# Kernel optimization log

Measured on AMD Instinct MI355X. Metric: run time of the kernel, lower is better.

Reference implementation:

```python
import math
import jax, jax.numpy as jnp
from jax import lax

D_MODEL = 1024
BATCH = 2
SEQ = 8192
DEPTH = 2

N_EVEN = (DEPTH + 1) // 2
N_ODD = DEPTH // 2

SSD_HEADS = 16
SSD_HEAD_DIM = 64
SSD_INNER = SSD_HEADS * SSD_HEAD_DIM
SSD_GROUPS = 2
SSD_STATE = 128
SSD_CHUNK = 128
SSD_CONV_DIM = SSD_INNER + 2 * SSD_GROUPS * SSD_STATE
CONV_WIDTH = 4
LRU_HEADS = 16
LRU_WIDTH = D_MODEL
LRU_BLOCK = LRU_WIDTH // LRU_HEADS
LRU_C = 8.0
IN_SPLITS = (SSD_INNER,
             SSD_INNER + SSD_CONV_DIM,
             SSD_INNER + SSD_CONV_DIM + SSD_HEADS,
             SSD_INNER + SSD_CONV_DIM + SSD_HEADS + LRU_WIDTH)
IN_COLS = IN_SPLITS[-1] + LRU_WIDTH
MIX_WIDTH = SSD_INNER + LRU_WIDTH
DIFF_HEADS = 8
DIFF_HEAD_DIM = 64
ROPE_DIM = DIFF_HEAD_DIM // 4
ROPE_THETA = 500000.0
Q_BLOCK = 128
D_FF = 4 * D_MODEL
ALPHA = (2 * DEPTH) ** 0.25
BETA = (8 * DEPTH) ** -0.25
EPS = 1e-5


def layer_norm(x, g, b):
    xf = x.astype(jnp.float32)
    mu = jnp.mean(xf, axis=-1, keepdims=True)
    var = jnp.mean(jnp.square(xf - mu), axis=-1, keepdims=True)
    return ((xf - mu) * lax.rsqrt(var + EPS)).astype(x.dtype) * g + b


def rms_normalize(x):
    xf = x.astype(jnp.float32)
    return (xf * lax.rsqrt(jnp.mean(jnp.square(xf), axis=-1, keepdims=True) + EPS)).astype(x.dtype)


def causal_conv(x, w, b):
    y = lax.conv_general_dilated(x, w[:, None, :], window_strides=(1,),
                                 padding=[(CONV_WIDTH - 1, 0)],
                                 dimension_numbers=('NWC', 'WIO', 'NWC'),
                                 feature_group_count=x.shape[-1])
    return y + b


def ssd_chunked(x, dt, a, bmat, cmat):
    bsz, s, h, p = x.shape
    g, n = bmat.shape[-2], bmat.shape[-1]
    r = h // g
    nc, l = s // SSD_CHUNK, SSD_CHUNK
    xdt = (x * dt[..., None]).reshape(bsz, nc, l, g, r, p)
    adt = (dt * a).reshape(bsz, nc, l, g, r).transpose(0, 3, 4, 1, 2)
    bc = bmat.reshape(bsz, nc, l, g, n)
    cc = cmat.reshape(bsz, nc, l, g, n)
    a_cum = jnp.cumsum(adt, axis=-1)
    causal = jnp.tril(jnp.ones((l, l), dtype=bool))
    seg = a_cum[..., :, None] - a_cum[..., None, :]
    decay = jnp.exp(jnp.where(causal, seg, -jnp.inf))
    cb = jnp.einsum('bclgn,bcsgn->bgcls', cc, bc)
    y_diag = jnp.einsum('bgcls,bgrcls,bcsgrp->bclgrp', cb, decay, xdt)
    decay_states = jnp.exp(a_cum[..., -1:] - a_cum)
    states = jnp.einsum('bcsgn,bgrcs,bcsgrp->bcgrpn', bc, decay_states, xdt)
    chunk_decay = jnp.exp(a_cum[..., -1])

    def step(hs, inp):
        st, dec = inp
        return dec[..., None, None] * hs + st, hs

    h0 = jnp.zeros(states.shape[:1] + states.shape[2:], states.dtype)
    _, prev = lax.scan(step, h0, (jnp.moveaxis(states, 1, 0), jnp.moveaxis(chunk_decay, 3, 0)))
    prev = jnp.moveaxis(prev, 0, 1)
    y_off = jnp.einsum('bclgn,bcgrpn,bgrcl->bclgrp', cc, prev, jnp.exp(a_cum))
    return (y_diag + y_off).reshape(bsz, s, h, p)


def rg_lru(x, w_a, b_a, w_x, b_x, lam):
    bsz, s, _ = x.shape
    xb = x.reshape(bsz, s, LRU_HEADS, LRU_BLOCK)
    r = jax.nn.sigmoid(jnp.einsum('bshi,hij->bshj', xb, w_a) + b_a).reshape(bsz, s, LRU_WIDTH)
    i = jax.nn.sigmoid(jnp.einsum('bshi,hij->bshj', xb, w_x) + b_x).reshape(bsz, s, LRU_WIDTH)
    log_a = (-LRU_C * r * jax.nn.softplus(-lam)).astype(jnp.float32)
    a = jnp.exp(log_a)
    mult = jnp.sqrt(jnp.maximum(-jnp.expm1(2.0 * log_a), 0.0))
    u = mult * (i * x).astype(jnp.float32)

    def combine(c1, c2):
        a1, b1 = c1
        a2, b2 = c2
        return a1 * a2, a2 * b1 + b2

    _, hs = lax.associative_scan(combine, (a, u), axis=1)
    return hs.astype(x.dtype)


def ssd_lru_mixer(x, w_in, ssm_conv_w, ssm_conv_b, dt_bias, a_log, d_skip, ssm_norm_w,
                  lru_conv_w, lru_conv_b, lru_w_a, lru_b_a, lru_w_x, lru_b_x, lru_lambda, w_out):
    bsz, s, _ = x.shape
    proj = x @ w_in
    z, xbc, dt_raw, gate_lru, x_lru = jnp.split(proj, IN_SPLITS, axis=-1)
    xbc = jax.nn.silu(causal_conv(xbc, ssm_conv_w, ssm_conv_b))
    xs, bm, cm = jnp.split(xbc, (SSD_INNER, SSD_INNER + SSD_GROUPS * SSD_STATE), axis=-1)
    dt = jax.nn.softplus(dt_raw + dt_bias)
    a = -jnp.exp(a_log)
    xh = xs.reshape(bsz, s, SSD_HEADS, SSD_HEAD_DIM)
    y = ssd_chunked(xh, dt, a, bm.reshape(bsz, s, SSD_GROUPS, SSD_STATE),
                    cm.reshape(bsz, s, SSD_GROUPS, SSD_STATE))
    y = (y + d_skip[:, None] * xh).reshape(bsz, s, SSD_INNER) * jax.nn.silu(z)
    y_a = rms_normalize(y.reshape(bsz, s, SSD_GROUPS, SSD_INNER // SSD_GROUPS)).reshape(bsz, s, SSD_INNER) * ssm_norm_w
    xl = causal_conv(x_lru, lru_conv_w, lru_conv_b)
    y_b = rg_lru(xl, lru_w_a, lru_b_a, lru_w_x, lru_b_x, lru_lambda) * jax.nn.gelu(gate_lru)
    return jnp.concatenate([y_a, y_b], axis=-1) @ w_out


def partial_rope(t, cos, sin):
    half = ROPE_DIM // 2
    t1, t2, rest = t[..., :half], t[..., half:ROPE_DIM], t[..., ROPE_DIM:]
    return jnp.concatenate([t1 * cos - t2 * sin, t2 * cos + t1 * sin, rest], axis=-1)


def diff_attention(x, positions, w_qkv, lq1, lk1, lq2, lk2, subln_w, w_out, lambda_init):
    bsz, s, _ = x.shape
    q, k, v = jnp.split(x @ w_qkv, 3, axis=-1)
    q = q.reshape(bsz, s, DIFF_HEADS, 2, DIFF_HEAD_DIM)
    k = k.reshape(bsz, s, DIFF_HEADS, 2, DIFF_HEAD_DIM)
    v = v.reshape(bsz, s, DIFF_HEADS, 2 * DIFF_HEAD_DIM)
    inv_freq = ROPE_THETA ** (-jnp.arange(0, ROPE_DIM, 2, dtype=jnp.float32) / ROPE_DIM)
    ang = positions.astype(jnp.float32)[..., None] * inv_freq
    cos = jnp.cos(ang)[:, :, None, None, :].astype(x.dtype)
    sin = jnp.sin(ang)[:, :, None, None, :].astype(x.dtype)
    q = partial_rope(q, cos, sin) * (DIFF_HEAD_DIM ** -0.5)
    k = partial_rope(k, cos, sin)
    lam = (jnp.exp(jnp.sum(lq1.astype(jnp.float32) * lk1.astype(jnp.float32)))
           - jnp.exp(jnp.sum(lq2.astype(jnp.float32) * lk2.astype(jnp.float32))) + lambda_init)
    nb = s // Q_BLOCK
    qb = q.reshape(bsz, nb, Q_BLOCK, DIFF_HEADS, 2, DIFF_HEAD_DIM).transpose(1, 0, 2, 3, 4, 5)
    key_pos = jnp.arange(s)

    def attend(args):
        qblk, start = args
        sc = jnp.einsum('bqhcd,bkhcd->bhcqk', qblk, k).astype(jnp.float32)
        qpos = start + jnp.arange(Q_BLOCK)
        sc = jnp.where(key_pos[None, :] <= qpos[:, None], sc, -jnp.inf)
        p = jax.nn.softmax(sc, axis=-1)
        attn = p[:, :, 0] - lam * p[:, :, 1]
        return jnp.einsum('bhqk,bkhe->bqhe', attn.astype(v.dtype), v)

    o = lax.map(attend, (qb, jnp.arange(nb) * Q_BLOCK))
    o = o.transpose(1, 0, 2, 3, 4).reshape(bsz, s, DIFF_HEADS, 2 * DIFF_HEAD_DIM)
    o = rms_normalize(o) * subln_w * (1.0 - lambda_init)
    return o.reshape(bsz, s, DIFF_HEADS * 2 * DIFF_HEAD_DIM) @ w_out


def sq_relu_mlp(x, w1, w2):
    return jnp.square(jax.nn.relu(x @ w1)) @ w2


def setup_inputs(seed: int = 0) -> dict:
    key = jax.random.key(seed)
    ks = jax.random.split(key, 40)

    def nrm(k, shape, scale):
        return jax.random.normal(k, shape, jnp.float32) * scale

    x = jax.random.normal(ks[0], (BATCH, SEQ, D_MODEL), jnp.float32)
    positions = jnp.broadcast_to(jnp.arange(SEQ, dtype=jnp.int32), (BATCH, SEQ))
    dt0 = jnp.exp(jax.random.uniform(ks[4], (N_EVEN, SSD_HEADS), jnp.float32,
                                     math.log(1e-3), math.log(1e-1)))
    lru_p = jax.random.uniform(ks[14], (N_EVEN, LRU_WIDTH), jnp.float32, 0.9, 0.999) ** (1.0 / LRU_C)
    return {
        "x": x,
        "positions": positions,
        "ssm_w_in": nrm(ks[1], (N_EVEN, D_MODEL, IN_COLS), D_MODEL ** -0.5),
        "ssm_conv_w": nrm(ks[2], (N_EVEN, CONV_WIDTH, SSD_CONV_DIM), CONV_WIDTH ** -0.5),
        "ssm_conv_b": nrm(ks[3], (N_EVEN, SSD_CONV_DIM), 0.02),
        "ssm_dt_bias": dt0 + jnp.log(-jnp.expm1(-dt0)),
        "ssm_a_log": jnp.log(jax.random.uniform(ks[5], (N_EVEN, SSD_HEADS), jnp.float32, 1.0, 16.0)),
        "ssm_d": 1.0 + nrm(ks[6], (N_EVEN, SSD_HEADS), 0.02),
        "ssm_norm_w": 1.0 + nrm(ks[7], (N_EVEN, SSD_INNER), 0.02),
        "lru_conv_w": nrm(ks[8], (N_EVEN, CONV_WIDTH, LRU_WIDTH), CONV_WIDTH ** -0.5),
        "lru_conv_b": nrm(ks[9], (N_EVEN, LRU_WIDTH), 0.02),
        "lru_w_a": nrm(ks[10], (N_EVEN, LRU_HEADS, LRU_BLOCK, LRU_BLOCK), LRU_BLOCK ** -0.5),
        "lru_b_a": nrm(ks[11], (N_EVEN, LRU_HEADS, LRU_BLOCK), 0.02),
        "lru_w_x": nrm(ks[12], (N_EVEN, LRU_HEADS, LRU_BLOCK, LRU_BLOCK), LRU_BLOCK ** -0.5),
        "lru_b_x": nrm(ks[13], (N_EVEN, LRU_HEADS, LRU_BLOCK), 0.02),
        "lru_lambda": jnp.log(lru_p) - jnp.log1p(-lru_p),
        "mix_w_out": nrm(ks[15], (N_EVEN, MIX_WIDTH, D_MODEL), BETA * MIX_WIDTH ** -0.5),
        "attn_w_qkv": nrm(ks[16], (N_ODD, D_MODEL, 3 * DIFF_HEADS * 2 * DIFF_HEAD_DIM), D_MODEL ** -0.5),
        "attn_lq1": nrm(ks[17], (N_ODD, DIFF_HEAD_DIM), 0.1),
        "attn_lk1": nrm(ks[18], (N_ODD, DIFF_HEAD_DIM), 0.1),
        "attn_lq2": nrm(ks[19], (N_ODD, DIFF_HEAD_DIM), 0.1),
        "attn_lk2": nrm(ks[20], (N_ODD, DIFF_HEAD_DIM), 0.1),
        "attn_subln_w": 1.0 + nrm(ks[21], (N_ODD, 2 * DIFF_HEAD_DIM), 0.02),
        "attn_w_out": nrm(ks[22], (N_ODD, DIFF_HEADS * 2 * DIFF_HEAD_DIM, D_MODEL),
                          BETA * (DIFF_HEADS * 2 * DIFF_HEAD_DIM) ** -0.5),
        "ln1_g": 1.0 + nrm(ks[23], (DEPTH, D_MODEL), 0.02),
        "ln1_b": nrm(ks[24], (DEPTH, D_MODEL), 0.02),
        "ff_w1": nrm(ks[25], (DEPTH, D_MODEL, D_FF), D_MODEL ** -0.5),
        "ff_w2": nrm(ks[26], (DEPTH, D_FF, D_MODEL), BETA * D_FF ** -0.5),
        "ln2_g": 1.0 + nrm(ks[27], (DEPTH, D_MODEL), 0.02),
        "ln2_b": nrm(ks[28], (DEPTH, D_MODEL), 0.02),
    }


def reference(x, positions, ssm_w_in, ssm_conv_w, ssm_conv_b, ssm_dt_bias, ssm_a_log, ssm_d,
              ssm_norm_w, lru_conv_w, lru_conv_b, lru_w_a, lru_b_a, lru_w_x, lru_b_x, lru_lambda,
              mix_w_out, attn_w_qkv, attn_lq1, attn_lk1, attn_lq2, attn_lk2, attn_subln_w,
              attn_w_out, ln1_g, ln1_b, ff_w1, ff_w2, ln2_g, ln2_b):
    for layer in range(DEPTH):
        i = layer // 2
        if layer % 2 == 0:
            mix = ssd_lru_mixer(x, ssm_w_in[i], ssm_conv_w[i], ssm_conv_b[i], ssm_dt_bias[i],
                                ssm_a_log[i], ssm_d[i], ssm_norm_w[i], lru_conv_w[i], lru_conv_b[i],
# ... rest of the reference not shown
```

## Files before the change

kernel.hip:

```cpp
#include <hip/hip_runtime.h>
#include <hip/hip_cooperative_groups.h>
#include <cstdio>
#include <cstdint>
#include <cmath>
namespace cg = cooperative_groups;
namespace pg8 {
#define PG8_LAS __attribute__((address_space(3)))
typedef unsigned short bf16_t;
typedef short bf16x8 __attribute__((ext_vector_type(8)));
typedef float f32x4 __attribute__((ext_vector_type(4)));
typedef unsigned u32x4 __attribute__((ext_vector_type(4)));
constexpr int BM = 256, BK = 64, HALF = 128, HTB = HALF * BK * 2  , STAGE_BYTES = 8 * HTB, NXCD = 8, WGM = 8;

__host__ __device__ __forceinline__ int lds_byte(int r, int c) { const int st = (r >> 4) * 2 + (c >> 5), rr = r & 15, cc = c & 31, ob = rr * 64 + cc * 2; return st * 1024 + (ob ^ (((ob >> 9) & 1) << 5)); }
__host__ __device__ __forceinline__ void stage_rc(int b, int& R, int& C) { const int st = b / 1024, sb = b % 1024, swz = sb ^ (((sb >> 9) & 1) << 5); R = (st >> 1) * 16 + swz / 64; C = (st & 1) * 32 + (swz % 64) / 2; }
__host__ __device__ __forceinline__ int perm32(int rho) { const int n = rho >> 4, i = rho & 15; return 8 * (i >> 2) + 4 * n + (i & 3); }

struct Unit { int pm, pn; };
struct Gemm { const bf16_t* A; const bf16_t* Bt; int M, N, K; };

struct StaticOrder {
    int nM, nN, nwg, G, c;
    __host__ __device__ void init(int M, int N, int G_, int c_) { nM = M / BM; nN = N / BM; nwg = nM * nN; G = G_; c = c_; }
    __host__ __device__ bool next(int i, Unit& u) const {
// ... 123 lines not shown
#undef PG8_LDB
#undef PG8_MMA
#undef PG8_WAIT_V
#undef PG8_WAIT_L
#undef PG8_BAR
#undef PG8_SCHED
}
}

typedef unsigned short u16;
typedef short bf16x8 __attribute__((ext_vector_type(8)));
typedef short bf16x4 __attribute__((ext_vector_type(4)));
typedef float f32x4 __attribute__((ext_vector_type(4)));
typedef float f32x2 __attribute__((ext_vector_type(2)));
typedef float f32x16 __attribute__((ext_vector_type(16)));
typedef unsigned u32x4 __attribute__((ext_vector_type(4)));
typedef unsigned u32x2 __attribute__((ext_vector_type(2)));

constexpr int SEQ = 8192, NB = 2, T = NB * SEQ, D = 1024, FF = 4096;
constexpr int NIN = 4864;
constexpr int IN_COLS = 4624;
constexpr float ALPHA = 1.41421356237f, LN_EPS = 1e-5f;
constexpr float LAMBDA_INIT = 0.35550906759f;
constexpr float QSCALE = 0.125f * 1.4426950408889634f;
constexpr size_t MiB = 1u << 20;
constexpr size_t WS_WIN = 0;
constexpr size_t WS_WOUT = WS_WIN + (size_t)NIN * D * 2;
constexpr size_t WS_W1 = WS_WOUT + (size_t)D * 2048 * 2;
constexpr size_t WS_W2 = WS_W1 + 2 * (size_t)FF * D * 2;
constexpr size_t WS_WQKV = WS_W2 + 2 * (size_t)FF * D * 2;
constexpr size_t WS_WAO = WS_WQKV + (size_t)3072 * D * 2;
constexpr size_t WS_WEND = WS_WAO + (size_t)D * D * 2;
static_assert(WS_WEND <= 54 * MiB, "weights");
constexpr size_t WS_DT = 54 * MiB;
constexpr size_t WS_ROPE = 55 * MiB;
constexpr size_t WS_CDEC = 56 * MiB;
constexpr size_t WS_LCA = 56 * MiB + 65536;
constexpr size_t WS_LCH = WS_LCA + 524288;
constexpr size_t WS_ZG = 58 * MiB;
constexpr size_t WS_XBC = 122 * MiB;
constexpr size_t WS_XL = 170 * MiB;
constexpr size_t WS_XB = 202 * MiB;
constexpr size_t WS_END = 234 * MiB;
constexpr size_t WS_H = 58 * MiB;
constexpr size_t WS_QK = 58 * MiB;
constexpr size_t WS_VT = 122 * MiB;
constexpr size_t WS_O = 154 * MiB;
constexpr size_t WS_BAR = 57 * MiB + 524288;
static_assert(WS_LCH + 524288 <= WS_BAR && WS_BAR + 16384 <= WS_ZG, "misc map");
constexpr int LDS_BYTES = 147456, MISC_OFF = 131072;

struct Params { const float* in[30]; float* out; unsigned char* ws; };

__device__ __forceinline__ unsigned f2bf(float f) { unsigned u = __builtin_bit_cast(unsigned, f); return (u + 0x7fffu + ((u >> 16) & 1u)) >> 16; }
__device__ __forceinline__ unsigned pk2(float lo, float hi) { return f2bf(lo) | (f2bf(hi) << 16); }
__device__ __forceinline__ float bf2f(unsigned v) { return __builtin_bit_cast(float, v << 16); }
__device__ __forceinline__ float bflo(unsigned w) { return __builtin_bit_cast(float, w << 16); }
__device__ __forceinline__ float bfhi(unsigned w) { return __builtin_bit_cast(float, w & 0xffff0000u); }
__device__ __forceinline__ int crow(int r, int hi) { return (r & 3) + 8 * (r >> 2) + 4 * hi; }
__device__ __forceinline__ f32x16 mfma32(bf16x8 a, bf16x8 b, f32x16 c) { return __builtin_amdgcn_mfma_f32_32x32x16_bf16(a, b, c, 0, 0, 0); }
__device__ __forceinline__ float softplusf(float x) { return x > 20.f ? x : log1pf(expf(x)); }
__device__ __forceinline__ float sigmoidf(float x) { return 1.f / (1.f + expf(-x)); }
__device__ __forceinline__ float fexp(float x) { return __builtin_amdgcn_exp2f(x * 1.4426950408889634f); }
__device__ __forceinline__ int opaque_tid() { int t = threadIdx.x; asm volatile("" : "+v"(t)); return t; }
__device__ __forceinline__ f32x16 zero16() { f32x16 z; for (int i = 0; i < 16; ++i) z[i] = 0.f; return z; }

template <int MODE> struct Epi {
    static constexpr bool PERM = true, AFTER_DRAIN = false;
    u16* o0; u16* o1; u16* o2; float* f0; const float* base; int ldc;
    __device__ __forceinline__ void operator()(const pg8::f32x4 (&acc)[2][2][4][2], const pg8::Unit& u, int wr, int wc, int fr, int fq) const {
#pragma unroll
        for (int ai = 0; ai < 2; ++ai)
#pragma unroll
            for (int m = 0; m < 4; ++m) {
                const int row = u.pm * 256 + ai * 128 + wr * 64 + m * 16 + fr;
#pragma unroll
                for (int bj = 0; bj < 2; ++bj) {
                    const int col0 = u.pn * 256 + bj * 128 + wc * 32 + 8 * fq;
                    f32x4 v0 = acc[ai][bj][m][0], v1 = acc[ai][bj][m][1];
                    if (MODE == 0) {
                        u16* dst;
                        if (u.pn < 8) dst = o0 + (size_t)row * 2048 + col0;
                        else if (u.pn < 14) dst = o1 + (size_t)row * 1536 + (col0 - 2048);
                        else if (u.pn < 18) dst = o2 + (size_t)row * 1024 + (col0 - 3584);
                        else { if (col0 < 4624) { float* d = f0 + (size_t)row * 16 + (col0 - 4608); *(f32x4*)d = v0; *(f32x4*)(d + 4) = v1; } continue; }
                        u32x4 w; w.x = pk2(v0[0], v0[1]); w.y = pk2(v0[2], v0[3]); w.z = pk2(v1[0], v1[1]); w.w = pk2(v1[2], v1[3]);
                        *(u32x4*)dst = w;
                    } else if (MODE == 1) {
                        const float* bs = base + (size_t)row * 1024 + col0; float* o = f0 + (size_t)row * 1024 + col0;
                        const f32x4 b0 = *(const f32x4*)bs, b1 = *(const f32x4*)(bs + 4);
                        *(f32x4*)o = b0 * ALPHA + v0; *(f32x4*)(o + 4) = b1 * ALPHA + v1;
                    } else if (MODE == 2) {
#pragma unroll
                        for (int i = 0; i < 4; ++i) { float a = fmaxf(v0[i], 0.f), b = fmaxf(v1[i], 0.f); v0[i] = a * a; v1[i] = b * b; }
                        u32x4 w; w.x = pk2(v0[0], v0[1]); w.y = pk2(v0[2], v0[3]); w.z = pk2(v1[0], v1[1]); w.w = pk2(v1[2], v1[3]);
                        *(u32x4*)(o0 + (size_t)row * ldc + col0) = w;
                    } else if (MODE == 3) {
                        if ((wc & 1) == 0) {
                            f32x4 p0, p1;
#pragma unroll
                            for (int i = 0; i < 4; ++i) { p0[i] = __shfl_xor(v0[i], 16); p1[i] = __shfl_xor(v1[i], 16); }
                            if (fq < 2) {
                                const float* rp = base + (size_t)row * 16;
                                const f32x4 c0 = *(const f32x4*)rp, c1 = *(const f32x4*)(rp + 4), s0 = *(const f32x4*)(rp + 8), s1 = *(const f32x4*)(rp + 12);
                                if (fq == 0) { v0 = v0 * c0 - p0 * s0; v1 = v1 * c1 - p1 * s1; }
                                else { v0 = v0 * c0 + p0 * s0; v1 = v1 * c1 + p1 * s1; }
                            }
                        }
                        if (col0 < 1024) { v0 = v0 * QSCALE; v1 = v1 * QSCALE; }
                        u32x4 w; w.x = pk2(v0[0], v0[1]); w.y = pk2(v0[2], v0[3]); w.z = pk2(v1[0], v1[1]); w.w = pk2(v1[2], v1[3]);
                        *(u32x4*)(o0 + (size_t)row * 2048 + col0) = w;
                    } else {
                        u32x4 w; w.x = pk2(v0[0], v0[1]); w.y = pk2(v0[2], v0[3]); w.z = pk2(v1[0], v1[1]); w.w = pk2(v1[2], v1[3]);
                        *(u32x4*)(o0 + (size_t)row * ldc + col0) = w;
                    }
// ... 66 lines not shown
    const int gw = blockIdx.x * 8 + wave, NGW = gridDim.x * 8;
    unsigned char* ws = P.ws;
    constexpr int I_IN = (D / 64) * (NIN / 32), I_OUT = (2048 / 64) * (D / 32), I_1 = (D / 64) * (FF / 32), I_2 = (FF / 64) * (D / 32), I_QKV = (D / 64) * (3072 / 32), I_AO = (D / 64) * (D / 32);
    constexpr int NITEMS = I_IN + I_OUT + 2 * I_1 + 2 * I_2 + I_QKV + I_AO;
    for (int it = gw; it < NITEMS; it += NGW) {
        int r = it;
        if (r < I_IN) { transpose_item<true>(P.in[2], D, IN_COLS, NIN / 32, (u16*)(ws + WS_WIN), scr, r, lane); continue; } r -= I_IN;
        if (r < I_OUT) { transpose_item<false>(P.in[16], 2048, D, D / 32, (u16*)(ws + WS_WOUT), scr, r, lane); continue; } r -= I_OUT;
        if (r < I_1) { transpose_item<false>(P.in[26], D, FF, FF / 32, (u16*)(ws + WS_W1), scr, r, lane); continue; } r -= I_1;
        if (r < I_1) { transpose_item<false>(P.in[26] + (size_t)D * FF, D, FF, FF / 32, (u16*)(ws + WS_W1) + (size_t)FF * D, scr, r, lane); continue; } r -= I_1;
        if (r < I_2) { transpose_item<false>(P.in[27], FF, D, D / 32, (u16*)(ws + WS_W2), scr, r, lane); continue; } r -= I_2;
        if (r < I_2) { transpose_item<false>(P.in[27] + (size_t)D * FF, FF, D, D / 32, (u16*)(ws + WS_W2) + (size_t)FF * D, scr, r, lane); continue; } r -= I_2;
        if (r < I_QKV) { transpose_item<false>(P.in[17], D, 3072, 3072 / 32, (u16*)(ws + WS_WQKV), scr, r, lane); continue; } r -= I_QKV;
        transpose_item<false>(P.in[23], D, D, D / 32, (u16*)(ws + WS_WAO), scr, r, lane);
    }
    for (int m = gw; m < T; m += NGW) {
        const f32x4* xr = (const f32x4*)(P.in[0] + (size_t)m * D) + lane; u32x2* o = (u32x2*)((u16*)(ws + WS_XB) + (size_t)m * D) + lane;
#pragma unroll
        for (int j = 0; j < 4; ++j) { const f32x4 x = xr[64 * j]; u32x2 w; w.x = pk2(x.x, x.y); w.y = pk2(x.z, x.w); o[64 * j] = w; }
    }
    const int* pos = (const int*)P.in[1]; float* rope = (float*)(ws + WS_ROPE);
    for (int e = blockIdx.x * 512 + tid; e < T * 8; e += gridDim.x * 512) {
        const int tok = e >> 3, i = e & 7;
        const float inv = powf(500000.0f, -(float)i * 0.125f);
        const float ang = (float)pos[tok] * inv;
        rope[tok * 16 + i] = cosf(ang); rope[tok * 16 + 8 + i] = sinf(ang);
    }
}

template <int NCH, int ROWS, bool SILU, bool TRANS>
__device__ __forceinline__ void conv_tile(const u16* src, int ld, int col0, const float* cw, const float* cb, int cld, size_t tokbase, int t0,
                                          unsigned char* dst, int RS, const float* rowscale, int tid) {
    static_assert(NCH * (128 / ROWS) == 512, "all 512 threads work");
    const int ch = tid % NCH, rg = tid / NCH, c0 = col0 + ch * 8;
    u32x4 in[ROWS + 3];
#pragma unroll
    for (int i = 0; i < ROWS + 3; ++i) { const int tr = t0 + rg * ROWS - 3 + i;
        if (tr >= 0) in[i] = *(const u32x4*)(src + (tokbase + tr) * ld + c0); else in[i] = (u32x4){0u, 0u, 0u, 0u}; }
    float out[ROWS][8];
#pragma unroll
    for (int hf = 0; hf < 2; ++hf) {
        f32x4 w[4];
#pragma unroll
        for (int k = 0; k < 4; ++k) w[k] = *(const f32x4*)(cw + (size_t)k * cld + c0 + 4 * hf);
        const f32x4 bias = *(const f32x4*)(cb + c0 + 4 * hf);
#pragma unroll
        for (int j = 0; j < ROWS; ++j) {
            const float rs = rowscale ? rowscale[rg * ROWS + j] : 1.f;
#pragma unroll
            for (int e = 0; e < 4; ++e) {
                float a = bias[e];
#pragma unroll
                for (int k = 0; k < 4; ++k) { const unsigned wd = in[j + k][2 * hf + (e >> 1)]; const float xv = (e & 1) ? bfhi(wd) : bflo(wd); a += w[k][e] * xv; }
                if (SILU) a = a / (1.f + expf(-a));
                out[j][4 * hf + e] = a * rs;
            }
        }
    }
    if (TRANS) {
#pragma unroll
        for (int e = 0; e < 8; ++e) {
            if (ROWS == 4) { u32x2 wv; wv.x = pk2(out[0][e], out[1][e]); wv.y = pk2(out[ROWS - 2][e], out[ROWS - 1][e]); *(u32x2*)(dst + (size_t)(ch * 8 + e) * RS + rg * 8) = wv; }
            else { *(unsigned*)(dst + (size_t)(ch * 8 + e) * RS + rg * 4) = pk2(out[0][e], out[1][e]); }
        }
    } else {
#pragma unroll
        for (int j = 0; j < ROWS; ++j) { u32x4 wv; wv.x = pk2(out[j][0], out[j][1]); wv.y = pk2(out[j][2], out[j][3]); wv.z = pk2(out[j][4], out[j][5]); wv.w = pk2(out[j][6], out[j][7]);
            *(u32x4*)(dst + (size_t)(rg * ROWS + j) * RS + ch * 16) = wv; }
    }
}

constexpr int R272 = 272;
__device__ __forceinline__ void ssd_dt_acum(const Params& P, float* s_dt, float* s_ac, int tok0, int g, int tid) {
    const float* dtraw = (const float*)(P.ws + WS_DT);
#pragma unroll
    for (int i = 0; i < 2; ++i) { const int idx = tid + 512 * i, hh = idx >> 7, l = idx & 127, hd = g * 8 + hh;
        s_dt[idx] = softplusf(dtraw[(size_t)(tok0 + l) * 16 + hd] + P.in[5][hd]); }
    __syncthreads();
#pragma unroll
    for (int i = 0; i < 2; ++i) { const int idx = tid + 512 * i, hh = idx >> 7, l = idx & 127, hd = g * 8 + hh;
        const float a = -expf(P.in[6][hd]); float s = 0.f;
        for (int q = 0; q <= l; ++q) s += s_dt[hh * 128 + q] * a;
        s_ac[idx] = s; }
    __syncthreads();
}

__device__ __forceinline__ void ssd_A_unit(const Params& P, unsigned char* lds, int b, int c, int g) {
    const int tid = opaque_tid(), lane = tid & 63, r32 = lane & 31, hi = lane >> 5, w = tid >> 6;
    unsigned char* BT = lds; unsigned char* XsT = lds + 34816;
    float* s_dt = (float*)(lds + 52224); float* s_ac = (float*)(lds + 56320); float* s_rs = (float*)(lds + 60416);
    const int tok0 = b * SEQ + c * 128;
    const u16* XBC = (const u16*)(P.ws + WS_XBC);
    ssd_dt_acum(P, s_dt, s_ac, tok0, g, tid);
    conv_tile<16, 4, true, true>(XBC, 1536, 1024 + g * 128, P.in[3], P.in[4], 1536, (size_t)b * SEQ, c * 128, BT, R272, nullptr, tid);
    for (int hh = 0; hh < 8; ++hh) {
        const int hd = g * 8 + hh;
        __syncthreads();
        if (tid < 128) s_rs[tid] = s_dt[hh * 128 + tid] * expf(s_ac[hh * 128 + 127] - s_ac[hh * 128 + tid]);
        __syncthreads();
        conv_tile<8, 2, true, true>(XBC, 1536, hd * 64, P.in[3], P.in[4], 1536, (size_t)b * SEQ, c * 128, XsT, R272, s_rs, tid);
        __syncthreads();
        const int mi = w >> 2, ni = w & 3;
        f32x16 acc = zero16();
#pragma unroll
        for (int k0 = 0; k0 < 8; ++k0) {
            const bf16x8 a = *(const bf16x8*)(XsT + (32 * mi + r32) * R272 + (16 * k0 + 8 * hi) * 2);
            const bf16x8 bb = *(const bf16x8*)(BT + (32 * ni + r32) * R272 + (16 * k0 + 8 * hi) * 2);
            acc = mfma32(a, bb, acc);
        }
        float* sp = P.out + ((size_t)(b * 64 + c) * 16 + hd) * 8192;
#pragma unroll
        for (int r = 0; r < 16; ++r) sp[(32 * mi + crow(r, hi)) * 128 + 32 * ni + r32] = acc[r];
        if (tid == 0) ((float*)(P.ws + WS_CDEC))[(b * 64 + c) * 16 + hd] = expf(s_ac[hh * 128 + 127]);
    }
    __syncthreads();
}

__device__ __forceinline__ void ssd_C_unit(const Params& P, unsigned char* lds, int b, int c, int g, u16* Y, int ldy) {
    const int tid = opaque_tid(), lane = tid & 63, r32 = lane & 31, hi = lane >> 5, w = tid >> 6;
    unsigned char* Cs = lds; unsigned char* Ms = lds + 34816; unsigned char* Ps = lds + 69632; unsigned char* Xt = lds + 87040;
    float* s_dt = (float*)(lds + 104448); float* s_ac = (float*)(lds + 108544); float* s_ssq = (float*)(lds + 112640);
    const int tok0 = b * SEQ + c * 128;
    const u16* XBC = (const u16*)(P.ws + WS_XBC); u16* ZG = (u16*)(P.ws + WS_ZG);
    if (tid < 128) s_ssq[tid] = 0.f;
    ssd_dt_acum(P, s_dt, s_ac, tok0, g, tid);
    conv_tile<16, 4, true, false>(XBC, 1536, 1280 + g * 128, P.in[3], P.in[4], 1536, (size_t)b * SEQ, c * 128, Cs, R272, nullptr, tid);
    conv_tile<16, 4, true, false>(XBC, 1536, 1024 + g * 128, P.in[3], P.in[4], 1536, (size_t)b * SEQ, c * 128, Ms, R272, nullptr, tid);
    __syncthreads();
    const int mi = w >> 1, nib = (w & 1) * 2;
    f32x16 cb[2];
#pragma unroll
    for (int t2 = 0; t2 < 2; ++t2) { const int ni = nib + t2; cb[t2] = zero16();
        if (ni <= mi) {
#pragma unroll
            for (int k0 = 0; k0 < 8; ++k0) {
                const bf16x8 a = *(const bf16x8*)(Cs + (32 * mi + r32) * R272 + (16 * k0 + 8 * hi) * 2);
                const bf16x8 bb = *(const bf16x8*)(Ms + (32 * ni + r32) * R272 + (16 * k0 + 8 * hi) * 2);
                cb[t2] = mfma32(a, bb, cb[t2]);
            } } }
    __syncthreads();
    unsigned cbp[2][8];
#pragma unroll
    for (int t2 = 0; t2 < 2; ++t2)
#pragma unroll
        for (int r = 0; r < 8; ++r) cbp[t2][r] = pk2(cb[t2][2 * r], cb[t2][2 * r + 1]);
    const int pt = w & 1;
#pragma unroll 1
    for (int hh = 0; hh < 8; ++hh) {
        const int hd = g * 8 + hh;
#pragma unroll
        for (int t2 = 0; t2 < 2; ++t2) { const int ni = nib + t2; const int s = 32 * ni + r32; const float acs = s_ac[hh * 128 + s], dts = s_dt[hh * 128 + s];
#pragma unroll
            for (int r = 0; r < 16; ++r) { const int l = 32 * mi + crow(r, hi);
                const float cbv = (r & 1) ? bfhi(cbp[t2][r >> 1]) : bflo(cbp[t2][r >> 1]);
                float v = 0.f; if (s <= l) v = cbv * fexp(s_ac[hh * 128 + l] - acs) * dts;
                *(u16*)(Ms + l * R272 + s * 2) = (u16)f2bf(v); } }
        conv_tile<8, 2, true, true>(XBC, 1536, hd * 64, P.in[3], P.in[4], 1536, (size_t)b * SEQ, c * 128, Xt, R272, nullptr, tid);
        { const float* sp = P.out + ((size_t)(b * 64 + c) * 16 + hd) * 8192;
#pragma unroll
            for (int i = 0; i < 4; ++i) { const int idx4 = tid + 512 * i, p = idx4 >> 5, n4 = (idx4 & 31) * 4; const f32x4 v = *(const f32x4*)(sp + p * 128 + n4);
                u32x2 wv; wv.x = pk2(v.x, v.y); wv.y = pk2(v.z, v.w); *(u32x2*)(Ps + p * R272 + n4 * 2) = wv; } }
        __syncthreads();
        f32x16 acc = zero16();
#pragma unroll
        for (int k0 = 0; k0 < 8; ++k0) {
            const bf16x8 a = *(const bf16x8*)(Cs + (32 * mi + r32) * R272 + (16 * k0 + 8 * hi) * 2);
            const bf16x8 bb = *(const bf16x8*)(Ps + (32 * pt + r32) * R272 + (16 * k0 + 8 * hi) * 2);
            acc = mfma32(a, bb, acc);
        }
#pragma unroll
        for (int r = 0; r < 16; ++r) acc[r] *= fexp(s_ac[hh * 128 + 32 * mi + crow(r, hi)]);
#pragma unroll
        for (int k0 = 0; k0 < 8; ++k0) {
            if (16 * k0 <= 32 * mi + 31) {
                const bf16x8 a = *(const bf16x8*)(Ms + (32 * mi + r32) * R272 + (16 * k0 + 8 * hi) * 2);
                const bf16x8 bb = *(const bf16x8*)(Xt + (32 * pt + r32) * R272 + (16 * k0 + 8 * hi) * 2);
                acc = mfma32(a, bb, acc);
            } }
        const float dsk = P.in[7][hd]; const int p = 32 * pt + r32;
#pragma unroll
        for (int r = 0; r < 16; ++r) { const int l = 32 * mi + crow(r, hi);
            const float xv = bf2f(*(const u16*)(Xt + p * R272 + l * 2));
            const float y = acc[r] + dsk * xv;
            u16* zp = Y + (size_t)(tok0 + l) * ldy + hd * 64 + p;
            const float z = bf2f(ZG[(size_t)(tok0 + l) * 2048 + hd * 64 + p]);
            const unsigned ygb = f2bf(y * z / (1.f + fexp(-z)));
            *zp = (u16)ygb;
            const float ygf = bf2f(ygb);
            float sq = ygf * ygf;
            sq += __shfl_xor(sq, 1); sq += __shfl_xor(sq, 2); sq += __shfl_xor(sq, 4); sq += __shfl_xor(sq, 8); sq += __shfl_xor(sq, 16);
            if (r32 == 0) atomicAdd(&s_ssq[l], sq); }
        __syncthreads();
    }
    float rs[16];
#pragma unroll
    for (int r = 0; r < 16; ++r) rs[r] = 1.f / sqrtf(s_ssq[32 * mi + crow(r, hi)] * (1.f / 512.f) + LN_EPS);
#pragma unroll 1
    for (int hh = 0; hh < 8; ++hh) { const int hd = g * 8 + hh, p = 32 * pt + r32; const float nw = P.in[8][hd * 64 + p];
#pragma unroll
        for (int r = 0; r < 16; ++r) { const int l = 32 * mi + crow(r, hi); u16* zp = Y + (size_t)(tok0 + l) * ldy + hd * 64 + p;
            const float yv = bf2f(*(volatile u16*)zp);
            *zp = (u16)f2bf(yv * rs[r] * nw); } }
    __syncthreads();
}

template <bool PHASE_C>
__device__ __forceinline__ void lru_unit(const Params& P, unsigned char* lds, int b, int c, int h, u16* Y, int ldy) {
    const int tid = opaque_tid(), lane = tid & 63, r32 = lane & 31, hi = lane >> 5, w = tid >> 6;
    unsigned char* Xs = lds; unsigned char* WaT = lds + 18432; unsigned char* WxT = lds + 27648;
    float* af = (float*)(lds + 36864); float* uf = (float*)(lds + 69632); float* segA = (float*)(lds + 102400); float* segH = (float*)(lds + 104448);
    const int tok0 = b * SEQ + c * 128;
    const u16* XL = (const u16*)(P.ws + WS_XL); u16* ZG = (u16*)(P.ws + WS_ZG);
    conv_tile<8, 2, false, false>(XL, 1024, h * 64, P.in[9], P.in[10], 1024, (size_t)b * SEQ, c * 128, Xs, 144, nullptr, tid);
    { const int i = tid >> 3, j0 = (tid & 7) * 8;
        const float* wa = P.in[11] + (size_t)h * 4096 + i * 64 + j0; const float* wx = P.in[13] + (size_t)h * 4096 + i * 64 + j0;
#pragma unroll
        for (int e4 = 0; e4 < 2; ++e4) { const f32x4 va = *(const f32x4*)(wa + 4 * e4), vx = *(const f32x4*)(wx + 4 * e4);
#pragma unroll
            for (int e = 0; e < 4; ++e) { *(u16*)(WaT + (j0 + 4 * e4 + e) * 144 + i * 2) = (u16)f2bf(va[e]); *(u16*)(WxT + (j0 + 4 * e4 + e) * 144 + i * 2) = (u16)f2bf(vx[e]); } } }
    __syncthreads();
    {
        const int mi = w >> 1, ni = w & 1;
        f32x16 accA = zero16(), accX = zero16();
#pragma unroll
        for (int k0 = 0; k0 < 4; ++k0) {
            const bf16x8 a = *(const bf16x8*)(Xs + (32 * mi + r32) * 144 + (16 * k0 + 8 * hi) * 2);
            const bf16x8 ba = *(const bf16x8*)(WaT + (32 * ni + r32) * 144 + (16 * k0 + 8 * hi) * 2);
            const bf16x8 bx = *(const bf16x8*)(WxT + (32 * ni + r32) * 144 + (16 * k0 + 8 * hi) * 2);
            accA = mfma32(a, ba, accA); accX = mfma32(a, bx, accX);
        }
        const int j = 32 * ni + r32, chn = h * 64 + j;
        const float ba_ = P.in[12][chn], bx_ = P.in[14][chn], sp = softplusf(-P.in[15][chn]);
#pragma unroll
        for (int r = 0; r < 16; ++r) { const int l = 32 * mi + crow(r, hi);
            const float rg = sigmoidf(accA[r] + ba_), ig = sigmoidf(accX[r] + bx_);
            const float la = -8.0f * rg * sp; const float a = expf(la); const float mult = sqrtf(fmaxf(-expm1f(2.f * la), 0.f));
            const float xl = bf2f(*(const u16*)(Xs + l * 144 + j * 2));
            af[l * 64 + j] = a; uf[l * 64 + j] = mult * (ig * xl); }
    }
    __syncthreads();
    const int j = tid & 63, seg = tid >> 6, chn = h * 64 + j;
    float Pp = 1.f, hl = 0.f;
#pragma unroll
    for (int i = 0; i < 16; ++i) { const int l = seg * 16 + i; const float a = af[l * 64 + j]; hl = a * hl + uf[l * 64 + j]; Pp *= a;
        if (PHASE_C) { uf[l * 64 + j] = hl; af[l * 64 + j] = Pp; } }
    segA[seg * 64 + j] = Pp; segH[seg * 64 + j] = hl;
    __syncthreads();
    float cin = PHASE_C ? ((const float*)(P.ws + WS_LCH))[(size_t)(b * 64 + c) * 1024 + chn] : 0.f;
    float At = 1.f;
    for (int s = 0; s < seg; ++s) { const float a = segA[s * 64 + j]; cin = a * cin + segH[s * 64 + j]; At *= a; }
    if (!PHASE_C) {
        if (seg == 7) { ((float*)(P.ws + WS_LCA))[(size_t)(b * 64 + c) * 1024 + chn] = At * Pp; ((float*)(P.ws + WS_LCH))[(size_t)(b * 64 + c) * 1024 + chn] = Pp * cin + hl; }
    } else {
#pragma unroll
        for (int i = 0; i < 16; ++i) { const int l = seg * 16 + i; const float hv = uf[l * 64 + j] + af[l * 64 + j] * cin;
            u16* gp = Y + (size_t)(tok0 + l) * ldy + chn; const float gt = bf2f(ZG[(size_t)(tok0 + l) * 2048 + 1024 + chn]);
            const float u_ = 0.7978845608028654f * (gt + 0.044715f * gt * gt * gt); const float th = 1.f - 2.f / (1.f + expf(2.f * u_));
            *gp = (u16)f2bf(hv * 0.5f * gt * (1.f + th)); }
    }
    __syncthreads();
}

__device__ __forceinline__ void scan_phase(const Params& P) {
    const int gtid = blockIdx.x * 512 + opaque_tid(), NT_ = gridDim.x * 512;
    float* st = P.out; const float* cdec = (const float*)(P.ws + WS_CDEC);
    for (int e2 = gtid; e2 < 2 * 16 * 4096; e2 += NT_) {
        const int bh = e2 >> 12, b = bh >> 4, h = bh & 15, off = (e2 & 4095) * 2;
        f32x2 prev = (f32x2){0.f, 0.f};
        for (int c0 = 0; c0 < 64; c0 += 8) {
            f32x2 tmp[8]; float dec[8];
#pragma unroll
            for (int q = 0; q < 8; ++q) { tmp[q] = *(const f32x2*)(st + ((size_t)(b * 64 + c0 + q) * 16 + h) * 8192 + off); dec[q] = cdec[(b * 64 + c0 + q) * 16 + h]; }
#pragma unroll
            for (int q = 0; q < 8; ++q) { *(f32x2*)(st + ((size_t)(b * 64 + c0 + q) * 16 + h) * 8192 + off) = prev; prev = prev * dec[q] + tmp[q]; }
        }
    }
    if (gtid < 2048) {
        const int b = gtid >> 10, chn = gtid & 1023; float hin = 0.f;
        const float* cA = (const float*)(P.ws + WS_LCA); float* cH = (float*)(P.ws + WS_LCH);
        for (int c0 = 0; c0 < 64; c0 += 8) {
            float A_[8], H_[8];
#pragma unroll
            for (int q = 0; q < 8; ++q) { A_[q] = cA[(size_t)(b * 64 + c0 + q) * 1024 + chn]; H_[q] = cH[(size_t)(b * 64 + c0 + q) * 1024 + chn]; }
#pragma unroll
            for (int q = 0; q < 8; ++q) { cH[(size_t)(b * 64 + c0 + q) * 1024 + chn] = hin; hin = A_[q] * hin + H_[q]; }
        }
    }
}

namespace att {
constexpr int KROW = 272, VROW = 136, KBYTES = 64 * KROW, VBYTES = 128 * VROW, BUF = KBYTES + VBYTES;
__device__ __forceinline__ void attn_unit(unsigned char* lds, const u16* QK, const u16* Vt, u16* O, const float* subln, float lam, int b, int h, int qb) {
    const int tid = opaque_tid(), lane = tid & 63, r32 = lane & 31, hi = lane >> 5, w = tid >> 6, qg = w >> 1, c = w & 1;
    const int q0 = qb * 128, qw = q0 + 32 * qg;
    const size_t rowbase = (size_t)b * SEQ;
    bf16x8 qf[4];
    { const u16* qp = QK + (rowbase + qw + r32) * 2048 + h * 128 + c * 64 + 8 * hi;
#pragma unroll
      for (int d0 = 0; d0 < 4; ++d0) qf[d0] = *(const bf16x8*)(qp + d0 * 16); }
    f32x16 o[4];
#pragma unroll
    for (int dt = 0; dt < 4; ++dt) o[dt] = zero16();
    float mrun = -1e30f, lrun = 0.f;
    const int NT = 2 * (qb + 1);
    const int krow = tid >> 4, kch = tid & 15, vrow = tid >> 3, vch = tid & 7;
    const u16* kg = QK + (rowbase + krow) * 2048 + 1024 + h * 128 + kch * 8;
    const u16* vg = Vt + (size_t)(h * 128 + vrow) * T + rowbase + vch * 8;
    u32x4 kr[2], vr[2];
#define ATT_LOAD(t) do { kr[0] = *(const u32x4*)(kg + (size_t)(t) * 64 * 2048); kr[1] = *(const u32x4*)(kg + (size_t)(t) * 64 * 2048 + 32 * 2048); \
                         vr[0] = *(const u32x4*)(vg + (size_t)(t) * 64); vr[1] = *(const u32x4*)(vg + (size_t)(t) * 64 + (size_t)64 * T); } while (0)
#define ATT_STORE(bufp) do { unsigned char* kb_ = (bufp); unsigned char* vb_ = kb_ + KBYTES; \
        *(u32x4*)(kb_ + krow * KROW + kch * 16) = kr[0]; *(u32x4*)(kb_ + (krow + 32) * KROW + kch * 16) = kr[1]; \
        *(u32x2*)(vb_ + vrow * VROW + vch * 16) = (u32x2){vr[0].x, vr[0].y}; *(u32x2*)(vb_ + vrow * VROW + vch * 16 + 8) = (u32x2){vr[0].z, vr[0].w}; \
        *(u32x2*)(vb_ + (vrow + 64) * VROW + vch * 16) = (u32x2){vr[1].x, vr[1].y}; *(u32x2*)(vb_ + (vrow + 64) * VROW + vch * 16 + 8) = (u32x2){vr[1].z, vr[1].w}; } while (0)
    ATT_LOAD(0); ATT_STORE(lds); __syncthreads();
    for (int t = 0; t < NT; ++t) {
        const unsigned char* kb = lds + (t & 1) * BUF; const unsigned char* vb = kb + KBYTES;
        if (t + 1 < NT) ATT_LOAD(t + 1);
        if (64 * t <= qw + 31) {
            bf16x8 pb[4];
            {
                f32x16 p0 = zero16(), p1 = zero16();
#pragma unroll
                for (int d0 = 0; d0 < 4; ++d0) {
                    const bf16x8 k0f = *(const bf16x8*)(kb + r32 * KROW + (c * 64 + d0 * 16 + 8 * hi) * 2);
                    const bf16x8 k1f = *(const bf16x8*)(kb + (32 + r32) * KROW + (c * 64 + d0 * 16 + 8 * hi) * 2);
                    p0 = mfma32(k0f, qf[d0], p0); p1 = mfma32(k1f, qf[d0], p1);
                }
                if (64 * t + 63 > qw) {
                    const int qgl = qw + r32;
#pragma unroll
                    for (int r = 0; r < 16; ++r) { const int kv = 64 * t + crow(r, hi); if (kv > qgl) p0[r] = -INFINITY; if (kv + 32 > qgl) p1[r] = -INFINITY; }
                }
                float mx = fmaxf(p0[0], p1[0]);
#pragma unroll
                for (int r = 1; r < 16; ++r) mx = fmaxf(mx, fmaxf(p0[r], p1[r]));
                mx = fmaxf(mx, __shfl_xor(mx, 32));
                const float mn = fmaxf(mrun, mx); const float f = __builtin_amdgcn_exp2f(mrun - mn); mrun = mn;
                float sum = 0.f;
#pragma unroll
                for (int r = 0; r < 16; ++r) { p0[r] = __builtin_amdgcn_exp2f(p0[r] - mn); p1[r] = __builtin_amdgcn_exp2f(p1[r] - mn); sum += p0[r] + p1[r]; }
                lrun = lrun * f + sum;
#pragma unroll
                for (int dt = 0; dt < 4; ++dt)
#pragma unroll
                    for (int r = 0; r < 16; ++r) o[dt][r] *= f;
#pragma unroll
                for (int s = 0; s < 2; ++s) {
                    u32x4 a, bq;
                    a.x = pk2(p0[8 * s + 0], p0[8 * s + 1]); a.y = pk2(p0[8 * s + 2], p0[8 * s + 3]); a.z = pk2(p0[8 * s + 4], p0[8 * s + 5]); a.w = pk2(p0[8 * s + 6], p0[8 * s + 7]);
                    bq.x = pk2(p1[8 * s + 0], p1[8 * s + 1]); bq.y = pk2(p1[8 * s + 2], p1[8 * s + 3]); bq.z = pk2(p1[8 * s + 4], p1[8 * s + 5]); bq.w = pk2(p1[8 * s + 6], p1[8 * s + 7]);
                    pb[s] = __builtin_bit_cast(bf16x8, a); pb[2 + s] = __builtin_bit_cast(bf16x8, bq);
                }
            }
#pragma unroll
            for (int dt = 0; dt < 4; ++dt)
#pragma unroll
                for (int s = 0; s < 4; ++s) {
                    const unsigned char* ap = vb + (32 * dt + r32) * VROW + (16 * s + 4 * hi) * 2;
                    const u32x2 lo = *(const u32x2*)ap, hi2 = *(const u32x2*)(ap + 16);
                    const bf16x8 vf = __builtin_bit_cast(bf16x8, (u32x4){lo.x, lo.y, hi2.x, hi2.y});
                    o[dt] = mfma32(vf, pb[s], o[dt]);
                }
        }
        if (t + 1 < NT) ATT_STORE(lds + ((t + 1) & 1) * BUF);
        __syncthreads();
    }
#undef ATT_LOAD
#undef ATT_STORE
    const float lt = lrun + __shfl_xor(lrun, 32);
    float* xb = (float*)lds + qg * 4096;
    if (c == 1) { const float inv = lam / lt;
#pragma unroll
        for (int dt = 0; dt < 4; ++dt)
#pragma unroll
            for (int r = 0; r < 16; ++r) xb[(32 * dt + crow(r, hi)) * 32 + r32] = o[dt][r] * inv; }
    __syncthreads();
    if (c == 0) {
        const float inv = 1.f / lt; float ssq = 0.f;
#pragma unroll
        for (int dt = 0; dt < 4; ++dt)
#pragma unroll
            for (int r = 0; r < 16; ++r) { const float v = o[dt][r] * inv - xb[(32 * dt + crow(r, hi)) * 32 + r32]; o[dt][r] = v; ssq += v * v; }
        ssq += __shfl_xor(ssq, 32);
        const float rstd = (1.f - LAMBDA_INIT) / sqrtf(ssq * (1.f / 128.f) + LN_EPS);
        u16* op = O + (rowbase + qw + r32) * 1024 + h * 128;
#pragma unroll
        for (int dt = 0; dt < 4; ++dt)
#pragma unroll
            for (int g4 = 0; g4 < 4; ++g4) { const int d = 32 * dt + 8 * g4 + 4 * hi; const f32x4 sw = *(const f32x4*)(subln + d);
                u32x2 wv; wv.x = pk2(o[dt][4 * g4 + 0] * rstd * sw.x, o[dt][4 * g4 + 1] * rstd * sw.y); wv.y = pk2(o[dt][4 * g4 + 2] * rstd * sw.z, o[dt][4 * g4 + 3] * rstd * sw.w);
                *(u32x2*)(op + d) = wv; }
    }
    __syncthreads();
}
}

__device__ __forceinline__ void attn_phase(const Params& P, unsigned char* lds) {
    float s1 = 0.f, s2 = 0.f;
    for (int i = 0; i < 64; ++i) { s1 += P.in[18][i] * P.in[19][i]; s2 += P.in[20][i] * P.in[21][i]; }
    const float lam = expf(s1) - expf(s2) + LAMBDA_INIT;
    const u16* QK = (const u16*)(P.ws + WS_QK); const u16* Vt = (const u16*)(P.ws + WS_VT); u16* O = (u16*)(P.ws + WS_O);
    for (int p = blockIdx.x; p < 512; p += gridDim.x) {
        const int bh = p >> 5, s = p & 31, b = bh >> 3, h = bh & 7;
        att::attn_unit(lds, QK, Vt, O, P.in[22], lam, b, h, 63 - s);
        att::attn_unit(lds, QK, Vt, O, P.in[22], lam, b, h, s);
    }
}

#define LAS __attribute__((address_space(3)))
#define XB_TMO      128
#define XB_XCNT(j)  (256  + 64 * (j))
#define XB_XSUB(j)  (1280 + 64 * (j))
#define XB_XGEN(j)  (2304 + 64 * (j))
#define XB_TOP      3328
#define XB_TOPGEN   3392
#define XCD_BAR_WORDS 3456
#define XB_SPIN_CAP (1u << 18)

__device__ __forceinline__ unsigned xb_ld(unsigned* p)              { return __hip_atomic_load(p, __ATOMIC_RELAXED, __HIP_MEMORY_SCOPE_AGENT); }
__device__ __forceinline__ unsigned xb_add(unsigned* p, unsigned v) { return __hip_atomic_fetch_add(p, v, __ATOMIC_RELAXED, __HIP_MEMORY_SCOPE_AGENT); }
__device__ __forceinline__ unsigned xb_xcc_id() { return (unsigned)__builtin_amdgcn_s_getreg((3 << 11) | 20) & 0xFu; }
#define XB_SPIN(cond, bar) do { unsigned _sp = 0; while (cond) { __builtin_amdgcn_s_sleep(1); \
    if ((++_sp & 255u) == 0u) { if (xb_ld(&(bar)[XB_TMO])) break; if (_sp > XB_SPIN_CAP) { atomicAdd(&(bar)[XB_TMO], 1u); break; } } } } while (0)

struct XcdBarrier {
    unsigned* bar; unsigned x;
    volatile LAS unsigned* st;
};

__device__ __forceinline__ XcdBarrier xcd_barrier_post(unsigned* bar, volatile LAS unsigned* st) {
    XcdBarrier b; b.bar = bar; b.x = xb_xcc_id(); b.st = st;
    if (threadIdx.x == 0) (void)xb_add(&bar[XB_XCNT(b.x)], 1u);
    return b;
}
__device__ __forceinline__ void xcd_barrier_complete(unsigned* bar, unsigned x, unsigned& nloc, unsigned& nx) {
    const unsigned G = gridDim.x * gridDim.y * gridDim.z;
    unsigned sum, cnt, mine, sp = 0u;
    for (;;) {
        sum = 0u; cnt = 0u; mine = 0u;
#pragma unroll
        for (unsigned j = 0; j < 16; ++j) { const unsigned c = xb_ld(&bar[XB_XCNT(j)]); sum += c; cnt += (c > 0u) ? 1u : 0u; mine = (j == x) ? c : mine; }
        if (sum == G) break;
        __builtin_amdgcn_s_sleep(1);
        if ((++sp & 255u) == 0u) { if (xb_ld(&bar[XB_TMO])) break; if (sp > XB_SPIN_CAP) { atomicAdd(&bar[XB_TMO], 1u); break; } }
    }
    nloc = mine > 0u ? mine : 1u; nx = cnt > 0u ? cnt : 1u;
}

__device__ __forceinline__ void xcd_barrier(const XcdBarrier& b) {
    asm volatile("s_waitcnt vmcnt(0)" ::: "memory");
    __syncthreads();
    if (threadIdx.x == 0) {
        unsigned* bar = b.bar;
        __builtin_amdgcn_s_waitcnt(0);
        unsigned nloc = b.st[0], nx = b.st[1];
// ... 123 lines not shown
```

Measured before the change: 2.254 ms.

## Use hardware bf16 convert and fast intrinsics, pipeline attention V loads, remap XCD

New measurement: 2.100 ms. -6.8%, faster.

```diff
diff --git a/kernel.hip b/kernel.hip
--- a/kernel.hip
+++ b/kernel.hip
@@ -199,15 +199,17 @@
 
 struct Params { const float* in[30]; float* out; unsigned char* ws; };
 
-__device__ __forceinline__ unsigned f2bf(float f) { unsigned u = __builtin_bit_cast(unsigned, f); return (u + 0x7fffu + ((u >> 16) & 1u)) >> 16; }
-__device__ __forceinline__ unsigned pk2(float lo, float hi) { return f2bf(lo) | (f2bf(hi) << 16); }
+typedef __bf16 hwbf16x2 __attribute__((ext_vector_type(2)));
+__device__ __forceinline__ unsigned pk2(float lo, float hi) { f32x2 v = {lo, hi}; return __builtin_bit_cast(unsigned, __builtin_convertvector(v, hwbf16x2)); }
+__device__ __forceinline__ unsigned f2bf(float f) { return pk2(f, 0.f) & 0xffffu; }
 __device__ __forceinline__ float bf2f(unsigned v) { return __builtin_bit_cast(float, v << 16); }
 __device__ __forceinline__ float bflo(unsigned w) { return __builtin_bit_cast(float, w << 16); }
 __device__ __forceinline__ float bfhi(unsigned w) { return __builtin_bit_cast(float, w & 0xffff0000u); }
 __device__ __forceinline__ int crow(int r, int hi) { return (r & 3) + 8 * (r >> 2) + 4 * hi; }
 __device__ __forceinline__ f32x16 mfma32(bf16x8 a, bf16x8 b, f32x16 c) { return __builtin_amdgcn_mfma_f32_32x32x16_bf16(a, b, c, 0, 0, 0); }
 __device__ __forceinline__ float softplusf(float x) { return x > 20.f ? x : log1pf(expf(x)); }
-__device__ __forceinline__ float sigmoidf(float x) { return 1.f / (1.f + expf(-x)); }
+__device__ __forceinline__ float frcp(float x) { return __builtin_amdgcn_rcpf(x); }
+__device__ __forceinline__ float sigmoidf(float x) { return __builtin_amdgcn_rcpf(1.f + __builtin_amdgcn_exp2f(-1.4426950408889634f * x)); }
 __device__ __forceinline__ float fexp(float x) { return __builtin_amdgcn_exp2f(x * 1.4426950408889634f); }
 __device__ __forceinline__ int opaque_tid() { int t = threadIdx.x; asm volatile("" : "+v"(t)); return t; }
 __device__ __forceinline__ f32x16 zero16() { f32x16 z; for (int i = 0; i < 16; ++i) z[i] = 0.f; return z; }
@@ -380,7 +382,7 @@
                 float a = bias[e];
 #pragma unroll
                 for (int k = 0; k < 4; ++k) { const unsigned wd = in[j + k][2 * hf + (e >> 1)]; const float xv = (e & 1) ? bfhi(wd) : bflo(wd); a += w[k][e] * xv; }
-                if (SILU) a = a / (1.f + expf(-a));
+                if (SILU) a = a * sigmoidf(a);
                 out[j][4 * hf + e] = a * rs;
             }
         }
@@ -424,7 +426,7 @@
     for (int hh = 0; hh < 8; ++hh) {
         const int hd = g * 8 + hh;
         __syncthreads();
-        if (tid < 128) s_rs[tid] = s_dt[hh * 128 + tid] * expf(s_ac[hh * 128 + 127] - s_ac[hh * 128 + tid]);
+        if (tid < 128) s_rs[tid] = s_dt[hh * 128 + tid] * fexp(s_ac[hh * 128 + 127] - s_ac[hh * 128 + tid]);
         __syncthreads();
         conv_tile<8, 2, true, true>(XBC, 1536, hd * 64, P.in[3], P.in[4], 1536, (size_t)b * SEQ, c * 128, XsT, R272, s_rs, tid);
         __syncthreads();
@@ -512,7 +514,7 @@
             const float y = acc[r] + dsk * xv;
             u16* zp = Y + (size_t)(tok0 + l) * ldy + hd * 64 + p;
             const float z = bf2f(ZG[(size_t)(tok0 + l) * 2048 + hd * 64 + p]);
-            const unsigned ygb = f2bf(y * z / (1.f + fexp(-z)));
+            const unsigned ygb = f2bf(y * z * sigmoidf(z));
             *zp = (u16)ygb;
             const float ygf = bf2f(ygb);
             float sq = ygf * ygf;
@@ -562,7 +564,9 @@
 #pragma unroll
         for (int r = 0; r < 16; ++r) { const int l = 32 * mi + crow(r, hi);
             const float rg = sigmoidf(accA[r] + ba_), ig = sigmoidf(accX[r] + bx_);
-            const float la = -8.0f * rg * sp; const float a = expf(la); const float mult = sqrtf(fmaxf(-expm1f(2.f * la), 0.f));
+            const float la = -8.0f * rg * sp; const float a = fexp(la); const float x2 = 2.f * la;
+            const float em = x2 > -0.25f ? -x2 * (1.f + x2 * (0.5f + x2 * (0.16666667f + x2 * (0.041666668f + x2 * (0.0083333338f + x2 * 0.0013888889f))))) : 1.f - fexp(x2);
+            const float mult = __builtin_amdgcn_sqrtf(fmaxf(em, 0.f));
             const float xl = bf2f(*(const u16*)(Xs + l * 144 + j * 2));
             af[l * 64 + j] = a; uf[l * 64 + j] = mult * (ig * xl); }
     }
@@ -583,7 +587,7 @@
 #pragma unroll
         for (int i = 0; i < 16; ++i) { const int l = seg * 16 + i; const float hv = uf[l * 64 + j] + af[l * 64 + j] * cin;
             u16* gp = Y + (size_t)(tok0 + l) * ldy + chn; const float gt = bf2f(ZG[(size_t)(tok0 + l) * 2048 + 1024 + chn]);
-            const float u_ = 0.7978845608028654f * (gt + 0.044715f * gt * gt * gt); const float th = 1.f - 2.f / (1.f + expf(2.f * u_));
+            const float u_ = 0.7978845608028654f * (gt + 0.044715f * gt * gt * gt); const float th = 1.f - 2.f * frcp(1.f + fexp(2.f * u_));
             *gp = (u16)f2bf(hv * 0.5f * gt * (1.f + th)); }
     }
     __syncthreads();
@@ -647,14 +651,22 @@
         if (t + 1 < NT) ATT_LOAD(t + 1);
         if (64 * t <= qw + 31) {
             bf16x8 pb[4];
+            bf16x8 kf0[4], kf1[4];
+#pragma unroll
+            for (int d0 = 0; d0 < 4; ++d0) {
+                kf0[d0] = *(const bf16x8*)(kb + r32 * KROW + (c * 64 + d0 * 16 + 8 * hi) * 2);
+                kf1[d0] = *(const bf16x8*)(kb + (32 + r32) * KROW + (c * 64 + d0 * 16 + 8 * hi) * 2);
+            }
+            f32x16 p0 = zero16(), p1 = zero16();
+#pragma unroll
+            for (int d0 = 0; d0 < 4; ++d0) { p0 = mfma32(kf0[d0], qf[d0], p0); p1 = mfma32(kf1[d0], qf[d0], p1); }
+            u32x2 vlo[8], vhi[8];
+#define ATT_VLD(i, dt, s) do { const unsigned char* ap_ = vb + (32 * (dt) + r32) * VROW + (16 * (s) + 4 * hi) * 2; vlo[i] = *(const u32x2*)ap_; vhi[i] = *(const u32x2*)(ap_ + 16); } while (0)
+#define ATT_VF(i) __builtin_bit_cast(bf16x8, (u32x4){vlo[i].x, vlo[i].y, vhi[i].x, vhi[i].y})
+#pragma unroll
+            for (int i = 0; i < 8; ++i) ATT_VLD(i, i >> 2, i & 3);
+            __builtin_amdgcn_sched_barrier(0);
             {
-                f32x16 p0 = zero16(), p1 = zero16();
-#pragma unroll
-                for (int d0 = 0; d0 < 4; ++d0) {
-                    const bf16x8 k0f = *(const bf16x8*)(kb + r32 * KROW + (c * 64 + d0 * 16 + 8 * hi) * 2);
-                    const bf16x8 k1f = *(const bf16x8*)(kb + (32 + r32) * KROW + (c * 64 + d0 * 16 + 8 * hi) * 2);
-                    p0 = mfma32(k0f, qf[d0], p0); p1 = mfma32(k1f, qf[d0], p1);
-                }
                 if (64 * t + 63 > qw) {
                     const int qgl = qw + r32;
 #pragma unroll
@@ -669,10 +681,12 @@
 #pragma unroll
                 for (int r = 0; r < 16; ++r) { p0[r] = __builtin_amdgcn_exp2f(p0[r] - mn); p1[r] = __builtin_amdgcn_exp2f(p1[r] - mn); sum += p0[r] + p1[r]; }
                 lrun = lrun * f + sum;
-#pragma unroll
-                for (int dt = 0; dt < 4; ++dt)
-#pragma unroll
-                    for (int r = 0; r < 16; ++r) o[dt][r] *= f;
+                if (__builtin_amdgcn_ballot_w64(f != 1.0f) != 0ull) {
+#pragma unroll
+                    for (int dt = 0; dt < 4; ++dt)
+#pragma unroll
+                        for (int r = 0; r < 16; ++r) o[dt][r] *= f;
+                }
 #pragma unroll
                 for (int s = 0; s < 2; ++s) {
                     u32x4 a, bq;
@@ -681,15 +695,18 @@
                     pb[s] = __builtin_bit_cast(bf16x8, a); pb[2 + s] = __builtin_bit_cast(bf16x8, bq);
                 }
             }
-#pragma unroll
-            for (int dt = 0; dt < 4; ++dt)
-#pragma unroll
-                for (int s = 0; s < 4; ++s) {
-                    const unsigned char* ap = vb + (32 * dt + r32) * VROW + (16 * s + 4 * hi) * 2;
-                    const u32x2 lo = *(const u32x2*)ap, hi2 = *(const u32x2*)(ap + 16);
-                    const bf16x8 vf = __builtin_bit_cast(bf16x8, (u32x4){lo.x, lo.y, hi2.x, hi2.y});
-                    o[dt] = mfma32(vf, pb[s], o[dt]);
-                }
+            __builtin_amdgcn_sched_barrier(0);
+#pragma unroll
+            for (int i = 0; i < 8; ++i) {
+                const bf16x8 vf = ATT_VF(i);
+                o[i >> 2] = mfma32(vf, pb[i & 3], o[i >> 2]);
+                ATT_VLD(i, 2 + (i >> 2), i & 3);
+            }
+            __builtin_amdgcn_sched_barrier(0);
+#pragma unroll
+            for (int i = 0; i < 8; ++i) { const bf16x8 vf = ATT_VF(i); o[2 + (i >> 2)] = mfma32(vf, pb[i & 3], o[2 + (i >> 2)]); }
+#undef ATT_VLD
+#undef ATT_VF
         }
         if (t + 1 < NT) ATT_STORE(lds + ((t + 1) & 1) * BUF);
         __syncthreads();
@@ -729,7 +746,8 @@
     for (int i = 0; i < 64; ++i) { s1 += P.in[18][i] * P.in[19][i]; s2 += P.in[20][i] * P.in[21][i]; }
     const float lam = expf(s1) - expf(s2) + LAMBDA_INIT;
     const u16* QK = (const u16*)(P.ws + WS_QK); const u16* Vt = (const u16*)(P.ws + WS_VT); u16* O = (u16*)(P.ws + WS_O);
-    for (int p = blockIdx.x; p < 512; p += gridDim.x) {
+    const int G_ = gridDim.x, vcu = (G_ % 8 == 0) ? ((int)blockIdx.x % 8) * (G_ / 8) + (int)blockIdx.x / 8 : (int)blockIdx.x;
+    for (int p = vcu; p < 512; p += G_) {
         const int bh = p >> 5, s = p & 31, b = bh >> 3, h = bh & 7;
         att::attn_unit(lds, QK, Vt, O, P.in[22], lam, b, h, 63 - s);
         att::attn_unit(lds, QK, Vt, O, P.in[22], lam, b, h, s);
```
